# Kernel optimization log

Measured on AMD Instinct MI355X. Metric: run time of the kernel, lower is better.

The kernel has to match this reference:

```python
"""Hybrid decoder trunk (2 layers) with Hymba-style parallel head groups.

Each layer: RMSNorm -> ONE combined input projection whose columns are partitioned
among three causal token mixers running in parallel on the same normalised input:
  A) multi-head latent attention (low-rank compressed q and kv, decoupled rotary key),
  B) differential attention (two softmax maps per head, difference weights the values,
     learned lambda, per-head RMSNorm scaled by (1 - lambda_init)),
  C) sliding-window (128) grouped-query attention with learned per-head sinks, in banded
     128-position blocks.
Head-group outputs are concatenated and passed through ONE output projection, added to the
residual; then RMSNorm -> dense SwiGLU FFN -> residual. A single T5 relative-position bias
table (32 causal log buckets x heads of B and C) is shared by both layers. 16 learned meta
tokens are prepended (positions 0..15) in a leading 128-slot block (slots 16..127 are
masked padding), so real tokens start exactly on a block boundary; they are dropped at the end.

Inputs: x (BATCH, SEQ, D_MODEL) float32 plus parameters (see setup_inputs).
Output: (BATCH, SEQ, D_MODEL).
"""
import math
import jax, jax.numpy as jnp
from jax import lax

D_MODEL = 1024
BATCH = 4
SEQ = 8192
DEPTH = 2

N_META = 16
BLK = 128
META_BLK = BLK

MLA_HEADS = 6
MLA_Q_RANK = 256
MLA_KV_RANK = 128
MLA_NOPE = 64
MLA_ROPE = 32
MLA_V = 64
ROPE_THETA = 10000.0

DIFF_HEADS = 4
DIFF_QK = 32
DIFF_V = 2 * DIFF_QK

SWA_HEADS = 6
SWA_KV_HEADS = 2
SWA_HD = 64
WINDOW = 128

REL_BUCKETS = 32
REL_MAX_DIST = 128
N_BIAS_HEADS = DIFF_HEADS + SWA_HEADS

D_FF = -(-(8 * D_MODEL) // (3 * 256)) * 256
NEG_INF = -1e30

IN_WIDTHS = (MLA_Q_RANK, MLA_KV_RANK, MLA_ROPE,
             DIFF_HEADS * 2 * DIFF_QK, DIFF_HEADS * 2 * DIFF_QK, DIFF_HEADS * DIFF_V,
             SWA_HEADS * SWA_HD, SWA_KV_HEADS * SWA_HD, SWA_KV_HEADS * SWA_HD)
D_IN = sum(IN_WIDTHS)
IN_OFFSETS = tuple(sum(IN_WIDTHS[:i + 1]) for i in range(len(IN_WIDTHS) - 1))
D_MIX = MLA_HEADS * MLA_V + DIFF_HEADS * DIFF_V + SWA_HEADS * SWA_HD


def rms_norm(x, g, eps=1e-6):
    xf = x.astype(jnp.float32)
    y = xf * lax.rsqrt(jnp.mean(xf * xf, axis=-1, keepdims=True) + eps)
    return (y * g.astype(jnp.float32)).astype(x.dtype)


def rotate(x, cos, sin):
    x1, x2 = jnp.split(x, 2, axis=-1)
    return jnp.concatenate([x1 * cos - x2 * sin, x2 * cos + x1 * sin], axis=-1)


def t5_bucket(q_pos, k_pos):
    """Causal T5 bucket of distance n = q_pos - k_pos >= 0."""
    n = jnp.maximum(q_pos - k_pos, 0)
    max_exact = REL_BUCKETS // 2
    nf = jnp.maximum(n, max_exact).astype(jnp.float32)
    large = max_exact + (jnp.log(nf / max_exact) / math.log(REL_MAX_DIST / max_exact)
                         * (REL_BUCKETS - max_exact)).astype(jnp.int32)
    large = jnp.minimum(large, REL_BUCKETS - 1)
    return jnp.where(n < max_exact, n, large)


def masked_softmax(logits, mask):
    z = jnp.where(mask, logits.astype(jnp.float32), NEG_INF)
    return jax.nn.softmax(z, axis=-1)


def mla_mixer(c_q, c_kv, k_rope, q_norm, w_qb, kv_norm, w_kvb, cos, sin, idx, valid):
    B, L, _ = c_q.shape
    q = (rms_norm(c_q, q_norm) @ w_qb).reshape(B, L, MLA_HEADS, MLA_NOPE + MLA_ROPE)
    q_nope = q[..., :MLA_NOPE]
    q_rot = rotate(q[..., MLA_NOPE:], cos[None, :, None], sin[None, :, None])
    kv = (rms_norm(c_kv, kv_norm) @ w_kvb).reshape(B, L, MLA_HEADS, MLA_NOPE + MLA_V)
    k_nope, v = kv[..., :MLA_NOPE], kv[..., MLA_NOPE:]
    k_rot = rotate(k_rope, cos[None], sin[None])
    scale = (MLA_NOPE + MLA_ROPE) ** -0.5

    def one_block(i):
        s = i * BLK
        qn = lax.dynamic_slice_in_dim(q_nope, s, BLK, axis=1)
        qr = lax.dynamic_slice_in_dim(q_rot, s, BLK, axis=1)
        logits = (jnp.einsum('bqhd,bkhd->bhqk', qn, k_nope)
                  + jnp.einsum('bqhd,bkd->bhqk', qr, k_rot)) * scale
        q_idx = s + jnp.arange(BLK)
        mask = (idx[None, :] <= q_idx[:, None]) & valid[None, :]
        p = masked_softmax(logits, mask).astype(v.dtype)
        return jnp.einsum('bhqk,bkhd->bqhd', p, v)

    out = lax.map(one_block, jnp.arange(L // BLK))
    return out.transpose(1, 0, 2, 3, 4).reshape(B, L, MLA_HEADS * MLA_V)


def diff_mixer(q, k, v, lam_p, sub_g, lam_init, bias_tab, pos, idx, valid):
    B, L, _ = q.shape
    q = q.reshape(B, L, DIFF_HEADS, 2, DIFF_QK)
    k = k.reshape(B, L, DIFF_HEADS, 2, DIFF_QK)
    v = v.reshape(B, L, DIFF_HEADS, DIFF_V)
    lp = lam_p.astype(jnp.float32)
    lam = jnp.exp(jnp.sum(lp[0] * lp[1])) - jnp.exp(jnp.sum(lp[2] * lp[3])) + lam_init
    scale = DIFF_QK ** -0.5

    def one_block(i):
        s = i * BLK
        qb = lax.dynamic_slice_in_dim(q, s, BLK, axis=1)
        q_idx = s + jnp.arange(BLK)
        q_pos = lax.dynamic_slice_in_dim(pos, s, BLK)
        bias = bias_tab[t5_bucket(q_pos[:, None], pos[None, :])]
        bias = bias.transpose(2, 0, 1).astype(jnp.float32)
        logits = jnp.einsum('bqhcd,bkhcd->bchqk', qb, k).astype(jnp.float32) * scale + bias[None, None]
        mask = (idx[None, :] <= q_idx[:, None]) & valid[None, :]
        p = masked_softmax(logits, mask)
        attn = (p[:, 0] - lam * p[:, 1]).astype(v.dtype)
        return jnp.einsum('bhqk,bkhd->bqhd', attn, v)

    out = lax.map(one_block, jnp.arange(L // BLK))
    out = out.transpose(1, 0, 2, 3, 4).reshape(B, L, DIFF_HEADS, DIFF_V)
    out = rms_norm(out, sub_g) * (1.0 - lam_init)
    return out.reshape(B, L, DIFF_HEADS * DIFF_V)


def swa_mixer(q, k, v, sinks, bias_tab, pos, real):
    B, L, _ = q.shape
    nb = L // BLK
    G, R = SWA_KV_HEADS, SWA_HEADS // SWA_KV_HEADS
    qb = q.reshape(B, nb, BLK, G, R, SWA_HD)
    kb = k.reshape(B, nb, BLK, G, SWA_HD)
    vb = v.reshape(B, nb, BLK, G, SWA_HD)

    def band(t, meta):
        prev = jnp.concatenate([t[:, :1], t[:, :-1]], axis=1)
        meta_b = jnp.broadcast_to(meta[:, None], (B, nb) + meta.shape[1:])
        return jnp.concatenate([meta_b, prev, t], axis=2)

    keys = band(kb, k.reshape(B, L, G, SWA_HD)[:, :N_META])
    vals = band(vb, v.reshape(B, L, G, SWA_HD)[:, :N_META])
    K = N_META + 2 * BLK
    blk = jnp.arange(nb)
    ar = jnp.arange(BLK)
    q_idx = blk[:, None] * BLK + ar[None, :]
    prev_idx = jnp.maximum(blk - 1, 0)[:, None] * BLK + ar[None, :]
    k_idx = jnp.concatenate([jnp.broadcast_to(jnp.arange(N_META), (nb, N_META)), prev_idx, q_idx], axis=1)
    in_band = jnp.arange(K) >= N_META
    q_pos, k_pos = pos[q_idx], pos[k_idx]
    causal = k_idx[:, None, :] <= q_idx[:, :, None]
    window_ok = (q_pos[:, :, None] - k_pos[:, None, :]) < WINDOW
    mask = causal & jnp.where(in_band[None, None, :], real[k_idx][:, None, :] & window_ok, True)
    bias = bias_tab[t5_bucket(q_pos[:, :, None], k_pos[:, None, :])]
    bias = bias.transpose(0, 3, 1, 2).reshape(nb, G, R, BLK, K).astype(jnp.float32)
    logits = jnp.einsum('bnqgrd,bnkgd->bngrqk', qb, keys).astype(jnp.float32) * (SWA_HD ** -0.5) + bias[None]
    logits = jnp.where(mask[None, :, None, None], logits, NEG_INF)
    sink = sinks.astype(jnp.float32).reshape(G, R)[None, None, :, :, None, None]
    m = jnp.maximum(jnp.max(logits, axis=-1, keepdims=True), sink)
    p = jnp.exp(logits - m)
    p = p / (jnp.sum(p, axis=-1, keepdims=True) + jnp.exp(sink - m))
    out = jnp.einsum('bngrqk,bnkgd->bnqgrd', p.astype(v.dtype), vals)
    return out.reshape(B, L, SWA_HEADS * SWA_HD)


def setup_inputs(seed: int = 0) -> dict:
    key = jax.random.key(seed)
    ks = jax.random.split(key, 20)
    n = jax.random.normal
    f32 = jnp.float32
    return {
        "x": n(ks[0], (BATCH, SEQ, D_MODEL), f32),
        "meta_tokens": n(ks[1], (N_META, D_MODEL), f32),
        "rel_bias": 0.5 * n(ks[2], (REL_BUCKETS, N_BIAS_HEADS), f32),
        "attn_norm": 1.0 + 0.02 * n(ks[3], (DEPTH, D_MODEL), f32),
        "w_in": n(ks[4], (DEPTH, D_MODEL, D_IN), f32) * D_MODEL ** -0.5,
        "mla_q_norm": 1.0 + 0.02 * n(ks[5], (DEPTH, MLA_Q_RANK), f32),
        "mla_w_qb": n(ks[6], (DEPTH, MLA_Q_RANK, MLA_HEADS * (MLA_NOPE + MLA_ROPE)), f32) * MLA_Q_RANK ** -0.5,
        "mla_kv_norm": 1.0 + 0.02 * n(ks[7], (DEPTH, MLA_KV_RANK), f32),
        "mla_w_kvb": n(ks[8], (DEPTH, MLA_KV_RANK, MLA_HEADS * (MLA_NOPE + MLA_V)), f32) * MLA_KV_RANK ** -0.5,
        "diff_lambda": 0.1 * n(ks[9], (DEPTH, 4, DIFF_QK), f32),
        "diff_subln": 1.0 + 0.02 * n(ks[10], (DEPTH, DIFF_V), f32),
        "swa_sinks": n(ks[11], (DEPTH, SWA_HEADS), f32),
        "w_out": n(ks[12], (DEPTH, D_MIX, D_MODEL), f32) * D_MIX ** -0.5,
        "ffn_norm": 1.0 + 0.02 * n(ks[13], (DEPTH, D_MODEL), f32),
        "w_gate": n(ks[14], (DEPTH, D_MODEL, D_FF), f32) * D_MODEL ** -0.5,
        "w_up": n(ks[15], (DEPTH, D_MODEL, D_FF), f32) * D_MODEL ** -0.5,
        "w_down": n(ks[16], (DEPTH, D_FF, D_MODEL), f32) * D_FF ** -0.5,
        "final_norm": 1.0 + 0.02 * n(ks[17], (D_MODEL,), f32),
    }


def reference(x, meta_tokens, rel_bias, attn_norm, w_in, mla_q_norm, mla_w_qb, mla_kv_norm, mla_w_kvb,
              diff_lambda, diff_subln, swa_sinks, w_out, ffn_norm, w_gate, w_up, w_down, final_norm):
    B = x.shape[0]
    meta = jnp.broadcast_to(meta_tokens.astype(x.dtype)[None], (B, N_META, D_MODEL))
    pad = jnp.zeros((B, META_BLK - N_META, D_MODEL), x.dtype)
    h = jnp.concatenate([meta, pad, x], axis=1)
    L = h.shape[1]
    idx = jnp.arange(L)
    real = idx >= META_BLK
    valid = real | (idx < N_META)
    pos = jnp.where(real, idx - META_BLK + N_META, jnp.minimum(idx, N_META - 1))
    inv_freq = ROPE_THETA ** (-jnp.arange(0, MLA_ROPE, 2, dtype=jnp.float32) / MLA_ROPE)
    ang = pos.astype(jnp.float32)[:, None] * inv_freq[None, :]
    cos, sin = jnp.cos(ang).astype(x.dtype), jnp.sin(ang).astype(x.dtype)
    bias_b, bias_c = rel_bias[:, :DIFF_HEADS], rel_bias[:, DIFF_HEADS:]

    for l in range(DEPTH):
        hn = rms_norm(h, attn_norm[l])
        proj = hn @ w_in[l]
        c_q, c_kv, k_rope, dq, dk, dv, sq, sk, sv = jnp.split(proj, IN_OFFSETS, axis=-1)
        y_a = mla_mixer(c_q, c_kv, k_rope, mla_q_norm[l], mla_w_qb[l], mla_kv_norm[l], mla_w_kvb[l],
                        cos, sin, idx, valid)
        lam_init = 0.8 - 0.6 * math.exp(-0.3 * l)
        y_b = diff_mixer(dq, dk, dv, diff_lambda[l], diff_subln[l], lam_init, bias_b, pos, idx, valid)
        y_c = swa_mixer(sq, sk, sv, swa_sinks[l], bias_c, pos, real)
        h = h + jnp.concatenate([y_a, y_b, y_c], axis=-1) @ w_out[l]
        hn = rms_norm(h, ffn_norm[l])
        h = h + (jax.nn.silu(hn @ w_gate[l]) * (hn @ w_up[l])) @ w_down[l]

    h = rms_norm(h, final_norm)
    return h[:, META_BLK:]
```

## Files before the change

### kernel.hip

```cpp
#include <hip/hip_runtime.h>
#include <hip/hip_cooperative_groups.h>
#include <cstdio>
#include <cstdint>
namespace cg = cooperative_groups;

typedef unsigned short bf16_t;
typedef short bf16x8 __attribute__((ext_vector_type(8)));
typedef float f32x4 __attribute__((ext_vector_type(4)));
typedef float f32x16 __attribute__((ext_vector_type(16)));
typedef unsigned u32x2 __attribute__((ext_vector_type(2)));
typedef unsigned u32x4 __attribute__((ext_vector_type(4)));
#define LAS __attribute__((address_space(3)))
typedef LAS unsigned char* ldsp_t;

constexpr int DM = 1024, SEQ = 8192, E = 8256  , NREAL = 32768, ROWS = 33024  ;
constexpr int DFF = 2816, N_IN = 2048, N_GU = 5632;
constexpr float LOG2E = 1.4426950408889634f;
constexpr float QSC_A = 0.10206207261596575f * LOG2E;
constexpr float QSC_D = 0.17677669529663687f * LOG2E;
constexpr float QSC_S = 0.125f * LOG2E;
constexpr float NEG = -1e30f;

constexpr size_t WS_CTL = 0;
constexpr size_t WS_ROPE = 4096;
// ... 206 lines not shown
    f32x4* p0 = (f32x4*)p; f32x4* p1 = (f32x4*)(p + 16); f32x4* p2 = (f32x4*)(p + 128); f32x4* p3 = (f32x4*)(p + 144);
    const f32x4 h0 = *p0, h1 = *p1, h2 = *p2, h3 = *p3;
    *p0 = h0 + a; *p1 = h1 + b; *p2 = h2 + c; *p3 = h3 + d;
  }
};

__device__ __forceinline__ float silu_mul(float g, float u) { return g * __builtin_amdgcn_rcpf(1.0f + __builtin_amdgcn_exp2f(-g * LOG2E)) * u; }
struct EpiGU {
  bf16_t* act;
  __device__ __forceinline__ void operator()(int row, int cb, int fq, f32x4 g0, f32x4 g1, f32x4 u0, f32x4 u1) const {
    bf16_t* p = act + (size_t)row * DFF + (cb >> 8) * 128 + (cb & 255) + fq * 4; f32x4 o0, o1;
#pragma unroll
    for (int j = 0; j < 4; ++j) { o0[j] = silu_mul(g0[j], u0[j]); o1[j] = silu_mul(g1[j], u1[j]); }
    store4bf(p, o0); store4bf(p + 16, o1);
  }
};

template <class Epi>
__device__ __forceinline__ void gemm_phase(const bf16_t* A, int lda, const bf16_t* Bt, int ldb, int M, int N, int K, Epi& epi) {
  const int nM = M / BM, nN = N / BM;
  for (int i = 0;; ++i) {
    int pm, pn; if (!tile_order(nM, nN, (long)i * gridDim.x + blockIdx.x, pm, pn)) break;
    gemm_tile(A, lda, Bt, ldb, K, pm * BM, pn * BM, epi);
  }
}

__device__ __forceinline__ void up_phase(const bf16_t* cqkv, const bf16_t* wqb, const bf16_t* wkvb, EpiUp& epi) {
  const int tid = ltid(), wid = tid >> 6, lane = tid & 63;
  for (int i = 0;; ++i) {
    int pm, pn; if (!tile_order(ROWS / BM, 6, (long)i * gridDim.x + blockIdx.x, pm, pn)) break;
    const int brow = pm * BM; const bool isq = pn < 3;
    LAS float* rsb = (LAS float*)(lds_raw + RS_OFF);
    for (int rr = 0; rr < 32; ++rr) {
      const int row = brow + wid * 32 + rr; float ss;
      if (isq) { const u32x2 w = *(const u32x2*)(cqkv + (size_t)row * 512 + lane * 4);
        const float a = bf2f(w.x & 0xffff), b = bf2f(w.x >> 16), c = bf2f(w.y & 0xffff), d = bf2f(w.y >> 16); ss = a * a + b * b + c * c + d * d; }
      else { const unsigned w = *(const unsigned*)(cqkv + (size_t)row * 512 + 256 + lane * 2); const float a = bf2f(w & 0xffff), b = bf2f(w >> 16); ss = a * a + b * b; }
      ss = wave_sum(ss);
      if (lane == 0) rsb[wid * 32 + rr] = rsqrtf(ss * (isq ? 1.0f / 256.0f : 1.0f / 128.0f) + 1e-6f);
    }
    epi.brow = brow;
    if (isq) gemm_tile(cqkv, 512, wqb, 256, 256, brow, pn * BM, epi);
    else {
      struct Shift { EpiUp* e; __device__ __forceinline__ void operator()(int row, int cb, int fq, f32x4 a, f32x4 b, f32x4 c, f32x4 d) const { (*e)(row, cb + 768, fq, a, b, c, d); } } sh{&epi};
      gemm_tile(cqkv + 256, 512, wkvb, 256, 256, brow, (pn - 3) * BM, sh);
    }
  }
}

__device__ __forceinline__ void norm_phase(const float* H, const float* g, bf16_t* HN) {
  const int lane = ltid() & 63, gw = blockIdx.x * 8 + (ltid() >> 6), nw = gridDim.x * 8;
  f32x4 gv[4];
#pragma unroll
  for (int i = 0; i < 4; ++i) gv[i] = *(const f32x4*)(g + lane * 4 + 256 * i);
  for (int row = gw; row < ROWS; row += nw) {
    const float* p = H + (size_t)row * DM + lane * 4; f32x4 v[4]; float ss = 0.f;
#pragma unroll
    for (int i = 0; i < 4; ++i) { v[i] = *(const f32x4*)(p + 256 * i); ss += v[i][0] * v[i][0] + v[i][1] * v[i][1] + v[i][2] * v[i][2] + v[i][3] * v[i][3]; }
    ss = wave_sum(ss); const float rs = rsqrtf(ss * (1.0f / 1024.0f) + 1e-6f);
    bf16_t* q = HN + (size_t)row * DM + lane * 4;
#pragma unroll
    for (int i = 0; i < 4; ++i) store4bf(q + 256 * i, v[i] * rs * gv[i]);
  }
}
__device__ __forceinline__ void init_phase(const float* x, const float* meta, const float* g, float* H, bf16_t* HN) {
  const int lane = ltid() & 63, gw = blockIdx.x * 8 + (ltid() >> 6), nw = gridDim.x * 8;
  f32x4 gv[4];
#pragma unroll
  for (int i = 0; i < 4; ++i) gv[i] = *(const f32x4*)(g + lane * 4 + 256 * i);
  for (int row = gw; row < ROWS; row += nw) {
    const float* p = row < NREAL ? x + (size_t)row * DM : meta + (size_t)((row - NREAL) & 15) * DM; const bool live = row < NREAL + 64;
    p += lane * 4; f32x4 v[4]; float ss = 0.f;
#pragma unroll
    for (int i = 0; i < 4; ++i) { v[i] = live ? *(const f32x4*)(p + 256 * i) : (f32x4){0.f, 0.f, 0.f, 0.f}; ss += v[i][0] * v[i][0] + v[i][1] * v[i][1] + v[i][2] * v[i][2] + v[i][3] * v[i][3]; }
    ss = wave_sum(ss); const float rs = rsqrtf(ss * (1.0f / 1024.0f) + 1e-6f);
    float* hq = H + (size_t)row * DM + lane * 4; bf16_t* q = HN + (size_t)row * DM + lane * 4;
#pragma unroll
    for (int i = 0; i < 4; ++i) { *(f32x4*)(hq + 256 * i) = v[i]; store4bf(q + 256 * i, v[i] * rs * gv[i]); }
  }
}
__device__ __forceinline__ void final_phase(const float* H, const float* g, float* out) {
  const int lane = ltid() & 63, gw = blockIdx.x * 8 + (ltid() >> 6), nw = gridDim.x * 8;
  f32x4 gv[4];
#pragma unroll
  for (int i = 0; i < 4; ++i) gv[i] = *(const f32x4*)(g + lane * 4 + 256 * i);
  for (int row = gw; row < NREAL; row += nw) {
    const float* p = H + (size_t)row * DM + lane * 4; f32x4 v[4]; float ss = 0.f;
#pragma unroll
    for (int i = 0; i < 4; ++i) { v[i] = *(const f32x4*)(p + 256 * i); ss += v[i][0] * v[i][0] + v[i][1] * v[i][1] + v[i][2] * v[i][2] + v[i][3] * v[i][3]; }
    ss = wave_sum(ss); const float rs = rsqrtf(ss * (1.0f / 1024.0f) + 1e-6f);
    float* q = out + (size_t)row * DM + lane * 4;
#pragma unroll
    for (int i = 0; i < 4; ++i) *(f32x4*)(q + 256 * i) = v[i] * rs * gv[i];
  }
}

__device__ __forceinline__ int rowmap(int id, int n) { return id == 0 ? n : id == 1 ? (n < 416 ? n : n + 96) : id == 2 ? ((n >> 7) * 256 + (n & 127)) : ((n >> 7) * 256 + 128 + (n & 127)); }
__device__ __forceinline__ void wt_job(const float* __restrict__ W, int K, int N, bf16_t* __restrict__ Wt, int ldo, int mapid, const float* __restrict__ gain, int rot) {
  LAS float* tile = (LAS float*)lds_raw;
  const int tid = ltid(), ntk = K / 64, ntn = N / 32, tot = ntk * ntn;
  const int vb = (blockIdx.x + rot) % gridDim.x;
  for (int t = vb; t < tot; t += gridDim.x) {
    const int k0 = (t % ntk) * 64, n0 = (t / ntk) * 32;
    { const int n = tid & 31, kk = tid >> 5;
#pragma unroll
      for (int i = 0; i < 4; ++i) { const int k = kk + 16 * i; float v = W[(size_t)(k0 + k) * N + n0 + n]; if (gain) v *= gain[k0 + k]; tile[n * 65 + k] = v; } }
    __syncthreads();
    if (tid < 256) { const int n = tid >> 3, kc = tid & 7; LAS const float* s = tile + n * 65 + kc * 8; u32x4 w;
      w.x = cvt_pk_bf16(s[0], s[1]); w.y = cvt_pk_bf16(s[2], s[3]); w.z = cvt_pk_bf16(s[4], s[5]); w.w = cvt_pk_bf16(s[6], s[7]);
      *(u32x4*)(Wt + (size_t)rowmap(mapid, n0 + n) * ldo + k0 + kc * 8) = w; }
    __syncthreads();
  }
}
__device__ __forceinline__ void zero_rows(bf16_t* p, int rows, int rowelems, int ld) {
  const int cpr = rowelems / 8, tot = rows * cpr;
  for (int i = blockIdx.x * 512 + ltid(); i < tot; i += gridDim.x * 512) { const int r = i / cpr, c = i % cpr; *(u32x4*)(p + (size_t)r * ld + c * 8) = (u32x4){0u, 0u, 0u, 0u}; }
}

__device__ __forceinline__ void prologue(const Params& P) {
  unsigned char* ws = P.ws; const int tid = ltid();
  if (blockIdx.x == 0 && tid < 64) {
    unsigned* ctl = (unsigned*)(ws + WS_CTL);
    if (tid < 8) ctl[tid] = 0u;
#pragma unroll
    for (int l = 0; l < 2; ++l) {
      const float* lp = P.dlam + l * 128; float v = tid < 32 ? lp[tid] * lp[32 + tid] : lp[64 + tid - 32] * lp[96 + tid - 32];
      v += __shfl_xor(v, 16); v += __shfl_xor(v, 8); v += __shfl_xor(v, 4); v += __shfl_xor(v, 2); v += __shfl_xor(v, 1);
      const float s01 = __shfl(v, 0), s23 = __shfl(v, 32); const float li = l == 0 ? 0.2f : 0.35550906f;
      if (tid == 0) ((float*)ctl)[8 + l] = __expf(s01) - __expf(s23) + li;
    }
  }
  { float2* rope = (float2*)(ws + WS_ROPE);
    for (int i = blockIdx.x * 512 + tid; i < 8208 * 16; i += gridDim.x * 512) { const float ang = (float)(i >> 4) * INVF[i & 15]; float s, c; sincosf(ang, &s, &c); rope[i] = make_float2(c, s); } }
  for (int l = 0; l < 2; ++l) {
    bf16_t* win = (bf16_t*)(ws + WS_WIN) + (size_t)l * N_IN * 1024; bf16_t* wqb = (bf16_t*)(ws + WS_WQB) + (size_t)l * 768 * 256; bf16_t* wkvb = (bf16_t*)(ws + WS_WKVB) + (size_t)l * 768 * 256;
    wt_job(P.w_in + (size_t)l * 1024 * 1824, 1024, 1824, win, 1024, 1, nullptr, 0);
    wt_job(P.w_gate + (size_t)l * 1024 * DFF, 1024, DFF, (bf16_t*)(ws + WS_WGU) + (size_t)l * N_GU * 1024, 1024, 2, nullptr, 144);
    wt_job(P.w_up + (size_t)l * 1024 * DFF, 1024, DFF, (bf16_t*)(ws + WS_WGU) + (size_t)l * N_GU * 1024, 1024, 3, nullptr, 16);
    wt_job(P.w_down + (size_t)l * DFF * 1024, DFF, 1024, (bf16_t*)(ws + WS_WDN) + (size_t)l * 1024 * DFF, DFF, 0, nullptr, 144);
    wt_job(P.w_out + (size_t)l * 1024 * 1024, 1024, 1024, (bf16_t*)(ws + WS_WOUT) + (size_t)l * 1024 * 1024, 1024, 0, nullptr, 16);
    wt_job(P.w_qb + (size_t)l * 256 * 576, 256, 576, wqb, 256, 0, P.q_norm + l * 256, 16);
    wt_job(P.w_kvb + (size_t)l * 128 * 768, 128, 768, wkvb, 256, 0, P.kv_norm + l * 128, 88);
    zero_rows(win + 416 * 1024, 96, 1024, 1024); zero_rows(win + 1920 * 1024, 128, 1024, 1024);
    zero_rows(wqb + 576 * 256, 192, 256, 256); zero_rows(wkvb + 128, 768, 128, 256);
  }
  zero_rows((bf16_t*)(ws + WS_KA) + 16 * 96, 24, 48 * 96, E * 96); zero_rows((bf16_t*)(ws + WS_VTA) + 16, 24 * 64, 48, E);
  zero_rows((bf16_t*)(ws + WS_KD) + 16 * 64, 16, 48 * 64, E * 64); zero_rows((bf16_t*)(ws + WS_VTD) + 16, 16 * 64, 48, E);
  zero_rows((bf16_t*)(ws + WS_KS) + 16 * 64, 8, 48 * 64, E * 64); zero_rows((bf16_t*)(ws + WS_VTS) + 16, 8 * 64, 48, E);
  init_phase(P.x, P.meta, P.attn_norm, (float*)(ws + WS_H), (bf16_t*)(ws + WS_HN));
}

struct SM { float m, l; f32x16 o0, o1; };

template <int MODE>
__device__ __forceinline__ void softmax_pv(f32x16& s0, f32x16& s1, SM& st, ldsp_t vb, LAS const float* tab, int t, int e_q, int posq, int hh, int r, bool lookup, bool need_mask, float cfar) {
  const int ekb = 64 * t + 8 * hh, koff = t == 0 ? 0 : 48, klim = t == 0 ? 16 : 0x7fffffff;
  if (MODE != 0) {
    if (lookup) {
#pragma unroll
      for (int i = 0; i < 16; ++i) { const int ek = ekb + (i & 7) + 16 * (i >> 3); int n0 = posq - (ek - koff), n1 = n0 - 32; n0 = min(max(n0, 0), 128); n1 = min(max(n1, 0), 128); s0[i] += tab[n0]; s1[i] += tab[n1]; }
    } else {
#pragma unroll
      for (int i = 0; i < 16; ++i) { s0[i] += cfar; s1[i] += cfar; }
    }
  }
  if (need_mask) {
#pragma unroll
    for (int i = 0; i < 16; ++i) { const int ek0 = ekb + (i & 7) + 16 * (i >> 3), ek1 = ek0 + 32;
      const bool v0 = (ek0 <= e_q) && (ek0 < klim) && (MODE != 2 || t == 0 || (e_q - ek0 < 128));
      const bool v1 = (ek1 <= e_q) && (ek1 < klim) && (MODE != 2 || t == 0 || (e_q - ek1 < 128));
      s0[i] = v0 ? s0[i] : NEG; s1[i] = v1 ? s1[i] : NEG; }
  }
  float zmax = NEG;
#pragma unroll
  for (int i = 0; i < 16; ++i) zmax = fmaxf(zmax, fmaxf(s0[i], s1[i]));
  zmax = fmaxf(zmax, __shfl_xor(zmax, 32));
  const float mn = fmaxf(st.m, zmax), alpha = __builtin_amdgcn_exp2f(st.m - mn); st.m = mn;
  float ls = 0.f;
#pragma unroll
  for (int i = 0; i < 16; ++i) { s0[i] = __builtin_amdgcn_exp2f(s0[i] - mn); s1[i] = __builtin_amdgcn_exp2f(s1[i] - mn); ls += s0[i] + s1[i]; }
  st.l = st.l * alpha + ls;
#pragma unroll
  for (int i = 0; i < 16; ++i) { st.o0[i] *= alpha; st.o1[i] *= alpha; }
  bf16x8 pf[2][2];
#pragma unroll
  for (int s2 = 0; s2 < 2; ++s2) {
    u32x4 w0, w1;
    w0.x = cvt_pk_bf16(s0[8 * s2 + 0], s0[8 * s2 + 1]); w0.y = cvt_pk_bf16(s0[8 * s2 + 2], s0[8 * s2 + 3]); w0.z = cvt_pk_bf16(s0[8 * s2 + 4], s0[8 * s2 + 5]); w0.w = cvt_pk_bf16(s0[8 * s2 + 6], s0[8 * s2 + 7]);
    w1.x = cvt_pk_bf16(s1[8 * s2 + 0], s1[8 * s2 + 1]); w1.y = cvt_pk_bf16(s1[8 * s2 + 2], s1[8 * s2 + 3]); w1.z = cvt_pk_bf16(s1[8 * s2 + 4], s1[8 * s2 + 5]); w1.w = cvt_pk_bf16(s1[8 * s2 + 6], s1[8 * s2 + 7]);
    pf[0][s2] = __builtin_bit_cast(bf16x8, w0); pf[1][s2] = __builtin_bit_cast(bf16x8, w1);
  }
#pragma unroll
  for (int kb = 0; kb < 2; ++kb)
#pragma unroll
    for (int s2 = 0; s2 < 2; ++s2) {
      const bf16x8 a0 = *(LAS const bf16x8*)(vb + r * 144 + (kb * 32 + s2 * 16 + hh * 8) * 2);
      const bf16x8 a1 = *(LAS const bf16x8*)(vb + (32 + r) * 144 + (kb * 32 + s2 * 16 + hh * 8) * 2);
      st.o0 = __builtin_amdgcn_mfma_f32_32x32x16_bf16(a0, pf[kb][s2], st.o0, 0, 0, 0);
      st.o1 = __builtin_amdgcn_mfma_f32_32x32x16_bf16(a1, pf[kb][s2], st.o1, 0, 0, 0);
    }
}

template <int MODE>
__device__ __forceinline__ void attn_item(const Params& P, int layer, int b, int h, int map, int qb) {
  constexpr int DK = MODE == 0 ? 96 : (MODE == 1 ? 32 : 64), KLD = MODE == 0 ? 96 : 64, NST = DK / 16, KSTR = DK * 2 + 16, CPR = DK / 8, KBUF = 64 * KSTR, VBUF = 64 * 144, BUFSZ = KBUF + VBUF;
  constexpr int NCH = 64 * CPR + 512, NLD = (NCH + 511) / 512;
  unsigned char* ws = P.ws;
  const int tid = ltid(), w = tid >> 6, lane = tid & 63, r = lane & 31, hh = lane >> 5;
  const ldsp_t lds = (ldsp_t)lds_raw;
  LAS float* tab = (LAS float*)(lds + 2 * BUFSZ);
  const bf16_t *qp, *kp, *vp; int bcol = 0;
  if (MODE == 0) { qp = (const bf16_t*)(ws + WS_QA) + (size_t)(b * 6 + h) * E * 96; kp = (const bf16_t*)(ws + WS_KA) + (size_t)(b * 6 + h) * E * 96; vp = (const bf16_t*)(ws + WS_VTA) + (size_t)(b * 6 + h) * 64 * E; }
  else if (MODE == 1) { qp = (const bf16_t*)(ws + WS_QD) + (size_t)(b * 4 + h) * E * 64 + map * 32; kp = (const bf16_t*)(ws + WS_KD) + (size_t)(b * 4 + h) * E * 64 + map * 32; vp = (const bf16_t*)(ws + WS_VTD) + (size_t)(b * 4 + h) * 64 * E; bcol = h; }
  else { const int g = h / 3; qp = (const bf16_t*)(ws + WS_QS) + (size_t)(b * 6 + h) * E * 64; kp = (const bf16_t*)(ws + WS_KS) + (size_t)(b * 2 + g) * E * 64; vp = (const bf16_t*)(ws + WS_VTS) + (size_t)(b * 2 + g) * 64 * E; bcol = 4 + h; }
  const bool meta = qb < 0;
  const int eq0 = meta ? 0 : 64 + 256 * qb + 32 * w, e_q = eq0 + r;
  const bool active = !meta || w == 0, qvalid = !meta || (w == 0 && r < 16);
  const int posq = pos_of_e(e_q);
  if (MODE != 0) { if (tid < 129) tab[tid] = P.rel_bias[T5B[tid] * 10 + bcol] * LOG2E; }
  bf16x8 qf[NST];
#pragma unroll
  for (int s = 0; s < NST; ++s) qf[s] = qvalid ? *(const bf16x8*)(qp + (size_t)e_q * KLD + s * 16 + hh * 8) : (bf16x8){0, 0, 0, 0, 0, 0, 0, 0};
  int tstart = 1, ntl;
  if (meta) ntl = 1; else if (MODE == 2) { tstart = max(1, 4 * qb - 1); ntl = 4 * qb + 6 - tstart; } else ntl = 4 * qb + 5;
  SM sa;
  sa.m = NEG; sa.l = 0.f;
#pragma unroll
  for (int i = 0; i < 16; ++i) { sa.o0[i] = 0.f; sa.o1[i] = 0.f; }
  if (MODE == 2) { sa.m = P.sinks[layer * 6 + h] * LOG2E; sa.l = hh == 0 ? 1.f : 0.f; }
  float cfar = 0.f; if (MODE == 1) cfar = P.rel_bias[31 * 10 + bcol] * LOG2E;
  u32x4 stg[NLD];
  auto issue = [&](int t) {
#pragma unroll
    for (int u = 0; u < NLD; ++u) { const int c = tid + 512 * u;
      if (c < 64 * CPR) { const int row = c / CPR, cc = c % CPR; stg[u] = *(const u32x4*)(kp + (size_t)(64 * t + row) * KLD + cc * 8); }
      else if (c < NCH) { const int c2 = c - 64 * CPR, row = c2 >> 3, cc = c2 & 7; stg[u] = *(const u32x4*)(vp + (size_t)row * E + 64 * t + cc * 8); } }
  };
  auto commit = [&](int bufi) {
    const ldsp_t kb_ = lds + bufi * BUFSZ;
#pragma unroll
    for (int u = 0; u < NLD; ++u) { const int c = tid + 512 * u;
      if (c < 64 * CPR) { const int row = c / CPR, cc = c % CPR; *(LAS u32x4*)(kb_ + row * KSTR + cc * 16) = stg[u]; }
      else if (c < NCH) { const int c2 = c - 64 * CPR, row = c2 >> 3, cc = c2 & 7; *(LAS u32x4*)(kb_ + KBUF + row * 144 + cc * 16) = stg[u]; } }
  };
  issue(0); commit(0);
  __syncthreads();
  const int pr = (r & 0x13) | ((r & 4) << 1) | ((r & 8) >> 1);
  for (int i = 0; i < ntl; ++i) {
    const int t = i == 0 ? 0 : tstart + i - 1;
    if (i + 1 < ntl) issue(tstart + i);
    bool skip = !active;
    if (t > 0) { if (64 * t > eq0 + 31) skip = true; if (MODE == 2 && eq0 - (64 * t + 63) >= 128) skip = true; }
    if (!skip) {
      const ldsp_t kbuf = lds + (i & 1) * BUFSZ, vbuf = kbuf + KBUF;
      const bool need_mask = t == 0 || (64 * t + 63 > eq0) || (MODE == 2 && (eq0 + 31 - 64 * t >= 128));
      const bool lookup = MODE != 0 && (t == 0 || MODE == 2 || (eq0 - (64 * t + 63) < 128));
      f32x16 s0, s1;
#pragma unroll
      for (int q = 0; q < 16; ++q) { s0[q] = 0.f; s1[q] = 0.f; }
#pragma unroll
      for (int s = 0; s < NST; ++s) {
        const bf16x8 a0 = *(LAS const bf16x8*)(kbuf + pr * KSTR + s * 32 + hh * 16);
        const bf16x8 a1 = *(LAS const bf16x8*)(kbuf + (32 + pr) * KSTR + s * 32 + hh * 16);
        s0 = __builtin_amdgcn_mfma_f32_32x32x16_bf16(a0, qf[s], s0, 0, 0, 0);
        s1 = __builtin_amdgcn_mfma_f32_32x32x16_bf16(a1, qf[s], s1, 0, 0, 0);
      }
      softmax_pv<MODE>(s0, s1, sa, vbuf, tab, t, e_q, posq, hh, r, lookup, need_mask, cfar);
    }
    if (i + 1 < ntl) commit((i + 1) & 1);
    __syncthreads();
  }
  const float la = sa.l + __shfl_xor(sa.l, 32), ia = 1.0f / la;
  if (qvalid) {
    const int row = meta ? NREAL + 16 * b + e_q : b * SEQ + (e_q - 64);
    if (MODE == 1) {
      float* yp = (float*)(ws + WS_DTMP) + ((size_t)map * ROWS + row) * 256 + h * 64 + 4 * hh;
#pragma unroll
      for (int g = 0; g < 4; ++g) {
        *(f32x4*)(yp + 8 * g) = (f32x4){sa.o0[4 * g] * ia, sa.o0[4 * g + 1] * ia, sa.o0[4 * g + 2] * ia, sa.o0[4 * g + 3] * ia};
        *(f32x4*)(yp + 32 + 8 * g) = (f32x4){sa.o1[4 * g] * ia, sa.o1[4 * g + 1] * ia, sa.o1[4 * g + 2] * ia, sa.o1[4 * g + 3] * ia};
      }
    } else {
      const int ycol = MODE == 0 ? h * 64 : 640 + h * 64;
      bf16_t* yp = (bf16_t*)(ws + WS_HN) + (size_t)row * DM + ycol + 4 * hh;
#pragma unroll
      for (int g = 0; g < 4; ++g) {
        store4bf(yp + 8 * g, (f32x4){sa.o0[4 * g] * ia, sa.o0[4 * g + 1] * ia, sa.o0[4 * g + 2] * ia, sa.o0[4 * g + 3] * ia});
        store4bf(yp + 32 + 8 * g, (f32x4){sa.o1[4 * g] * ia, sa.o1[4 * g + 1] * ia, sa.o1[4 * g + 2] * ia, sa.o1[4 * g + 3] * ia});
      }
    }
  }
}

constexpr int N_BIG = 32 * 56, N_SWA = 32 * 24, N_META = 80, N_ITEMS = N_BIG + N_SWA + N_META;
__device__ __forceinline__ void attn_phase(const Params& P, int layer) {
  unsigned* ctr = (unsigned*)(P.ws + WS_CTL) + layer;
  LAS volatile int* slot = (LAS volatile int*)(lds_raw + SLOT_OFF);
  for (;;) {
    __syncthreads();
    if (ltid() == 0) *slot = (int)atomicAdd(ctr, 1u);
    __syncthreads();
    const int idx = *slot;
    if (idx >= N_ITEMS) break;
    if (idx < N_BIG) { const int qb = 31 - idx / 56, j = idx % 56;
      if (j < 32) { if (EN & 16) attn_item<1>(P, layer, j >> 3, (j >> 1) & 3, j & 1, qb); } else { if (EN & 8) attn_item<0>(P, layer, (j - 32) / 6, (j - 32) % 6, 0, qb); } }
    else if (idx < N_BIG + N_SWA) { const int j = idx - N_BIG, qb = j / 24, rem = j % 24; if (EN & 32) attn_item<2>(P, layer, rem / 6, rem % 6, 0, qb); }
    else { const int j = idx - N_BIG - N_SWA;
      if (j < 24) { if (EN & 8) attn_item<0>(P, layer, j / 6, j % 6, 0, -1); } else if (j < 56) { const int k = j - 24; if (EN & 16) attn_item<1>(P, layer, k >> 3, (k >> 1) & 3, k & 1, -1); } else { const int k = j - 56; if (EN & 32) attn_item<2>(P, layer, k / 6, k % 6, 0, -1); } }
  }
}

__device__ __forceinline__ void diff_combine(const Params& P, int layer) {
  const int lane = ltid() & 63, gw = blockIdx.x * 8 + (ltid() >> 6), nw = gridDim.x * 8;
  const float lam = ((const float*)(P.ws + WS_CTL))[8 + layer], li = layer == 0 ? 0.2f : 0.35550906f;
  const f32x4 g = *(const f32x4*)(P.subln + layer * 64 + (lane & 15) * 4);
  const float* d0 = (const float*)(P.ws + WS_DTMP); const float* d1 = d0 + (size_t)ROWS * 256;
  for (int row = gw; row < NREAL + 64; row += nw) {
    const f32x4 a = *(const f32x4*)(d0 + (size_t)row * 256 + lane * 4), b = *(const f32x4*)(d1 + (size_t)row * 256 + lane * 4);
    f32x4 y = a - b * lam;
    float ss = y[0] * y[0] + y[1] * y[1] + y[2] * y[2] + y[3] * y[3];
    ss += __shfl_xor(ss, 8); ss += __shfl_xor(ss, 4); ss += __shfl_xor(ss, 2); ss += __shfl_xor(ss, 1);
    const float rs = rsqrtf(ss * (1.0f / 64.0f) + 1e-6f) * (1.0f - li);
    store4bf((bf16_t*)(P.ws + WS_HN) + (size_t)row * DM + 384 + lane * 4, y * rs * g);
  }
}

__global__ void __launch_bounds__(512) mega(Params P) {
  cg::grid_group grid = cg::this_grid();
  unsigned char* ws = P.ws;
  if (EN & 1) prologue(P);
  grid.sync();
  float* H = (float*)(ws + WS_H); bf16_t* HN = (bf16_t*)(ws + WS_HN); bf16_t* CQKV = (bf16_t*)(ws + WS_CQKV);
  const float2* rope = (const float2*)(ws + WS_ROPE);
  for (int l = 0; l < 2; ++l) {
    if (l > 0) { norm_phase(H, P.attn_norm + l * DM, HN); grid.sync(); }
    { EpiIn e; e.cqkv = CQKV; e.ka = (bf16_t*)(ws + WS_KA); e.qd = (bf16_t*)(ws + WS_QD); e.kd = (bf16_t*)(ws + WS_KD); e.vtd = (bf16_t*)(ws + WS_VTD);
      e.qs = (bf16_t*)(ws + WS_QS); e.ks = (bf16_t*)(ws + WS_KS); e.vts = (bf16_t*)(ws + WS_VTS); e.rope = rope;
      if (EN & 2) gemm_phase(HN, DM, (const bf16_t*)(ws + WS_WIN) + (size_t)l * N_IN * 1024, 1024, ROWS, N_IN, 1024, e); }
    grid.sync();
    { EpiUp e; e.qa = (bf16_t*)(ws + WS_QA); e.ka = (bf16_t*)(ws + WS_KA); e.vta = (bf16_t*)(ws + WS_VTA); e.rope = rope; e.brow = 0;
      if (EN & 4) up_phase(CQKV, (const bf16_t*)(ws + WS_WQB) + (size_t)l * 768 * 256, (const bf16_t*)(ws + WS_WKVB) + (size_t)l * 768 * 256, e); }
    grid.sync();
    attn_phase(P, l);
    grid.sync();
    diff_combine(P, l);
    grid.sync();
    if (EN & 64) { EpiResid e; e.H = H; gemm_phase(HN, DM, (const bf16_t*)(ws + WS_WOUT) + (size_t)l * 1024 * 1024, 1024, ROWS, 1024, 1024, e); }
    grid.sync();
    norm_phase(H, P.ffn_norm + l * DM, HN);
    grid.sync();
    if (EN & 128) { EpiGU e; e.act = (bf16_t*)(ws + WS_ACT); gemm_phase(HN, DM, (const bf16_t*)(ws + WS_WGU) + (size_t)l * N_GU * 1024, 1024, ROWS, N_GU, 1024, e); }
    grid.sync();
    if (EN & 256) { EpiResid e; e.H = H; gemm_phase((const bf16_t*)(ws + WS_ACT), DFF, (const bf16_t*)(ws + WS_WDN) + (size_t)l * 1024 * DFF, DFF, ROWS, 1024, DFF, e); }
    grid.sync();
  }
  final_phase(H, P.final_norm, P.out);
}

extern "C" void kernel_launch(void* const* d_in, const int* in_sizes, int n_in, void* d_out, int out_size, void* d_ws, size_t ws_size, hipStream_t stream) {
  static int grid_blocks = 0;
  if (!grid_blocks) {
    int dev = 0, cus = 0, per_cu = 0;
    (void)hipGetDevice(&dev);
    (void)hipDeviceGetAttribute(&cus, hipDeviceAttributeMultiprocessorCount, dev);
    (void)hipFuncSetAttribute((const void*)mega, hipFuncAttributeMaxDynamicSharedMemorySize, LDS_BYTES);
    (void)hipOccupancyMaxActiveBlocksPerMultiprocessor(&per_cu, (const void*)mega, 512, LDS_BYTES);
    if (per_cu < 1) per_cu = 1;
    grid_blocks = cus * per_cu;
    if (ws_size < WS_END) { fprintf(stderr, "workspace too small: %zu < %zu\n", ws_size, (size_t)WS_END); }
  }
  Params p{};
  const float** pp = (const float**)&p;
  for (int i = 0; i < 18; ++i) pp[i] = (const float*)d_in[i];
  p.out = (float*)d_out; p.ws = (unsigned char*)d_ws;
  void* args[] = {&p};
  hipError_t e = hipLaunchCooperativeKernel((const void*)mega, dim3(grid_blocks), dim3(512), args, LDS_BYTES, stream);
  if (e != hipSuccess) fprintf(stderr, "cooperative launch failed: %s (grid %d)\n", hipGetErrorString(e), grid_blocks);
}
```

Measured before the change: 4.938 ms.

## Software-pipeline attention QK^T one tile ahead of softmax-PV with split K/V buffers

Restructures the attention tile loop so the QK^T MFMAs for the next key tile are issued while the softmax and PV of the current tile run, using two ping-ponged score register sets and K prefetched two tiles ahead. K and V get separate double buffers, so each loads on its own schedule. It also specializes softmax_pv via template flags for mask and bias lookup, folds the far-bias constant into the score init, uses v_max3 for the row max, and adds sched_group_barrier hints to interleave LDS reads with MFMAs. In exchange, register pressure rises from the extra score accumulators, which may lower occupancy.

```diff
diff --git a/kernel.hip b/kernel.hip
--- a/kernel.hip
+++ b/kernel.hip
@@ -382,28 +382,16 @@
 
 struct SM { float m, l; f32x16 o0, o1; };
 
-template <int MODE>
-__device__ __forceinline__ void softmax_pv(f32x16& s0, f32x16& s1, SM& st, ldsp_t vb, LAS const float* tab, int t, int e_q, int posq, int hh, int r, bool lookup, bool need_mask, float cfar) {
-  const int ekb = 64 * t + 8 * hh, koff = t == 0 ? 0 : 48, klim = t == 0 ? 16 : 0x7fffffff;
-  if (MODE != 0) {
-    if (lookup) {
-#pragma unroll
-      for (int i = 0; i < 16; ++i) { const int ek = ekb + (i & 7) + 16 * (i >> 3); int n0 = posq - (ek - koff), n1 = n0 - 32; n0 = min(max(n0, 0), 128); n1 = min(max(n1, 0), 128); s0[i] += tab[n0]; s1[i] += tab[n1]; }
-    } else {
-#pragma unroll
-      for (int i = 0; i < 16; ++i) { s0[i] += cfar; s1[i] += cfar; }
-    }
-  }
-  if (need_mask) {
-#pragma unroll
-    for (int i = 0; i < 16; ++i) { const int ek0 = ekb + (i & 7) + 16 * (i >> 3), ek1 = ek0 + 32;
-      const bool v0 = (ek0 <= e_q) && (ek0 < klim) && (MODE != 2 || t == 0 || (e_q - ek0 < 128));
-      const bool v1 = (ek1 <= e_q) && (ek1 < klim) && (MODE != 2 || t == 0 || (e_q - ek1 < 128));
-      s0[i] = v0 ? s0[i] : NEG; s1[i] = v1 ? s1[i] : NEG; }
-  }
-  float zmax = NEG;
-#pragma unroll
-  for (int i = 0; i < 16; ++i) zmax = fmaxf(zmax, fmaxf(s0[i], s1[i]));
+__device__ __forceinline__ float max3f(float a, float b, float c) { float r; asm("v_max3_f32 %0, %1, %2, %3" : "=v"(r) : "v"(a), "v"(b), "v"(c)); return r; }
+
+__device__ __forceinline__ void softmax_core(f32x16& s0, f32x16& s1, SM& st, ldsp_t vb, int hh, int r) {
+  float zmax = max3f(s0[0], s0[1], s0[2]);
+#pragma unroll
+  for (int k = 0; k < 6; ++k) zmax = max3f(zmax, s0[3 + 2 * k], s0[4 + 2 * k]);
+  zmax = max3f(zmax, s0[15], s1[0]);
+#pragma unroll
+  for (int k = 0; k < 7; ++k) zmax = max3f(zmax, s1[1 + 2 * k], s1[2 + 2 * k]);
+  zmax = fmaxf(zmax, s1[15]);
   zmax = fmaxf(zmax, __shfl_xor(zmax, 32));
   const float mn = fmaxf(st.m, zmax), alpha = __builtin_amdgcn_exp2f(st.m - mn); st.m = mn;
   float ls = 0.f;
@@ -429,16 +417,40 @@
       st.o0 = __builtin_amdgcn_mfma_f32_32x32x16_bf16(a0, pf[kb][s2], st.o0, 0, 0, 0);
       st.o1 = __builtin_amdgcn_mfma_f32_32x32x16_bf16(a1, pf[kb][s2], st.o1, 0, 0, 0);
     }
+  __builtin_amdgcn_sched_group_barrier(0x100, 4, 1);
+  __builtin_amdgcn_sched_group_barrier(0x8, 2, 1); __builtin_amdgcn_sched_group_barrier(0x100, 2, 1);
+  __builtin_amdgcn_sched_group_barrier(0x8, 2, 1); __builtin_amdgcn_sched_group_barrier(0x100, 2, 1);
+  __builtin_amdgcn_sched_group_barrier(0x8, 4, 1);
+}
+
+template <int MODE, bool lookup, int MK>
+__device__ __forceinline__ void softmax_pv(f32x16& s0, f32x16& s1, SM& st, ldsp_t vb, LAS const float* tab, int t, int e_q, int posq, int hh, int r, bool mask_rt) {
+  const bool need_mask = MK == 1 || (MK == 2 && mask_rt);
+  const int ekb = 64 * t + 8 * hh, koff = t == 0 ? 0 : 48, klim = t == 0 ? 16 : 0x7fffffff;
+  if (MODE != 0) {
+    if (lookup) {
+#pragma unroll
+      for (int i = 0; i < 16; ++i) { const int ek = ekb + (i & 7) + 16 * (i >> 3); int n0 = posq - (ek - koff), n1 = n0 - 32; n0 = min(max(n0, 0), 128); n1 = min(max(n1, 0), 128); s0[i] += tab[n0]; s1[i] += tab[n1]; }
+    }
+  }
+  if (need_mask) {
+#pragma unroll
+    for (int i = 0; i < 16; ++i) { const int ek0 = ekb + (i & 7) + 16 * (i >> 3), ek1 = ek0 + 32;
+      const bool v0 = (ek0 <= e_q) && (ek0 < klim) && (MODE != 2 || t == 0 || (e_q - ek0 < 128));
+      const bool v1 = (ek1 <= e_q) && (ek1 < klim) && (MODE != 2 || t == 0 || (e_q - ek1 < 128));
+      s0[i] = v0 ? s0[i] : NEG; s1[i] = v1 ? s1[i] : NEG; }
+  }
+  softmax_core(s0, s1, st, vb, hh, r);
 }
 
 template <int MODE>
 __device__ __forceinline__ void attn_item(const Params& P, int layer, int b, int h, int map, int qb) {
-  constexpr int DK = MODE == 0 ? 96 : (MODE == 1 ? 32 : 64), KLD = MODE == 0 ? 96 : 64, NST = DK / 16, KSTR = DK * 2 + 16, CPR = DK / 8, KBUF = 64 * KSTR, VBUF = 64 * 144, BUFSZ = KBUF + VBUF;
-  constexpr int NCH = 64 * CPR + 512, NLD = (NCH + 511) / 512;
+  constexpr int DK = MODE == 0 ? 96 : (MODE == 1 ? 32 : 64), KLD = MODE == 0 ? 96 : 64, NST = DK / 16, KSTR = DK * 2 + 16, CPR = DK / 8, KBUF = 64 * KSTR, VBUF = 64 * 144;
+  constexpr int NKC = 64 * CPR, NLK = (NKC + 511) / 512;
   unsigned char* ws = P.ws;
   const int tid = ltid(), w = tid >> 6, lane = tid & 63, r = lane & 31, hh = lane >> 5;
   const ldsp_t lds = (ldsp_t)lds_raw;
-  LAS float* tab = (LAS float*)(lds + 2 * BUFSZ);
+  LAS float* tab = (LAS float*)(lds + 2 * KBUF + 2 * VBUF);
   const bf16_t *qp, *kp, *vp; int bcol = 0;
   if (MODE == 0) { qp = (const bf16_t*)(ws + WS_QA) + (size_t)(b * 6 + h) * E * 96; kp = (const bf16_t*)(ws + WS_KA) + (size_t)(b * 6 + h) * E * 96; vp = (const bf16_t*)(ws + WS_VTA) + (size_t)(b * 6 + h) * 64 * E; }
   else if (MODE == 1) { qp = (const bf16_t*)(ws + WS_QD) + (size_t)(b * 4 + h) * E * 64 + map * 32; kp = (const bf16_t*)(ws + WS_KD) + (size_t)(b * 4 + h) * E * 64 + map * 32; vp = (const bf16_t*)(ws + WS_VTD) + (size_t)(b * 4 + h) * 64 * E; bcol = h; }
@@ -459,47 +471,65 @@
   for (int i = 0; i < 16; ++i) { sa.o0[i] = 0.f; sa.o1[i] = 0.f; }
   if (MODE == 2) { sa.m = P.sinks[layer * 6 + h] * LOG2E; sa.l = hh == 0 ? 1.f : 0.f; }
   float cfar = 0.f; if (MODE == 1) cfar = P.rel_bias[31 * 10 + bcol] * LOG2E;
-  u32x4 stg[NLD];
-  auto issue = [&](int t) {
-#pragma unroll
-    for (int u = 0; u < NLD; ++u) { const int c = tid + 512 * u;
-      if (c < 64 * CPR) { const int row = c / CPR, cc = c % CPR; stg[u] = *(const u32x4*)(kp + (size_t)(64 * t + row) * KLD + cc * 8); }
-      else if (c < NCH) { const int c2 = c - 64 * CPR, row = c2 >> 3, cc = c2 & 7; stg[u] = *(const u32x4*)(vp + (size_t)row * E + 64 * t + cc * 8); } }
+  u32x4 stK[NLK], stV;
+  auto issueK = [&](int t) {
+#pragma unroll
+    for (int u = 0; u < NLK; ++u) { const int c = tid + 512 * u; if (c < NKC) { const int row = c / CPR, cc = c % CPR; stK[u] = *(const u32x4*)(kp + (size_t)(64 * t + row) * KLD + cc * 8); } }
   };
-  auto commit = [&](int bufi) {
-    const ldsp_t kb_ = lds + bufi * BUFSZ;
-#pragma unroll
-    for (int u = 0; u < NLD; ++u) { const int c = tid + 512 * u;
-      if (c < 64 * CPR) { const int row = c / CPR, cc = c % CPR; *(LAS u32x4*)(kb_ + row * KSTR + cc * 16) = stg[u]; }
-      else if (c < NCH) { const int c2 = c - 64 * CPR, row = c2 >> 3, cc = c2 & 7; *(LAS u32x4*)(kb_ + KBUF + row * 144 + cc * 16) = stg[u]; } }
+  auto issueV = [&](int t) { const int row = tid >> 3, cc = tid & 7; stV = *(const u32x4*)(vp + (size_t)row * E + 64 * t + cc * 8); };
+  auto commitK = [&](int bufi) {
+#pragma unroll
+    for (int u = 0; u < NLK; ++u) { const int c = tid + 512 * u; if (c < NKC) { const int row = c / CPR, cc = c % CPR; *(LAS u32x4*)(lds + bufi * KBUF + row * KSTR + cc * 16) = stK[u]; } }
   };
-  issue(0); commit(0);
+  auto commitV = [&](int bufi) { const int row = tid >> 3, cc = tid & 7; *(LAS u32x4*)(lds + 2 * KBUF + bufi * VBUF + row * 144 + cc * 16) = stV; };
+  auto tile_of = [&](int i) { return i == 0 ? 0 : tstart + i - 1; };
+  auto skipf = [&](int t) { bool sk = !active; if (t > 0) { if (64 * t > eq0 + 31) sk = true; if (MODE == 2 && eq0 - (64 * t + 63) >= 128) sk = true; } return sk; };
+  const int pr = (r & 0x13) | ((r & 4) << 1) | ((r & 8) >> 1);
+  auto lookf = [&](int t) { return MODE != 0 && (t == 0 || MODE == 2 || (eq0 - (64 * t + 63) < 128)); };
+  auto qk = [&](f32x16& s0, f32x16& s1, int bufi, int t) {
+    const ldsp_t kbuf = lds + bufi * KBUF;
+    const float init = (MODE == 1 && !lookf(t)) ? cfar : 0.f;
+#pragma unroll
+    for (int q = 0; q < 16; ++q) { s0[q] = init; s1[q] = init; }
+#pragma unroll
+    for (int s = 0; s < NST; ++s) {
+      const bf16x8 a0 = *(LAS const bf16x8*)(kbuf + pr * KSTR + s * 32 + hh * 16);
+      const bf16x8 a1 = *(LAS const bf16x8*)(kbuf + (32 + pr) * KSTR + s * 32 + hh * 16);
+      s0 = __builtin_amdgcn_mfma_f32_32x32x16_bf16(a0, qf[s], s0, 0, 0, 0);
+      s1 = __builtin_amdgcn_mfma_f32_32x32x16_bf16(a1, qf[s], s1, 0, 0, 0);
+    }
+    __builtin_amdgcn_sched_group_barrier(0x100, 4, 0);
+#pragma unroll
+    for (int s = 0; s < NST - 2; ++s) { __builtin_amdgcn_sched_group_barrier(0x8, 2, 0); __builtin_amdgcn_sched_group_barrier(0x100, 2, 0); }
+    __builtin_amdgcn_sched_group_barrier(0x8, 4, 0);
+  };
+  issueK(0); issueV(0); commitK(0); commitV(0);
+  if (ntl > 1) { issueK(tile_of(1)); commitK(1); }
   __syncthreads();
-  const int pr = (r & 0x13) | ((r & 4) << 1) | ((r & 8) >> 1);
-  for (int i = 0; i < ntl; ++i) {
-    const int t = i == 0 ? 0 : tstart + i - 1;
-    if (i + 1 < ntl) issue(tstart + i);
-    bool skip = !active;
-    if (t > 0) { if (64 * t > eq0 + 31) skip = true; if (MODE == 2 && eq0 - (64 * t + 63) >= 128) skip = true; }
-    if (!skip) {
-      const ldsp_t kbuf = lds + (i & 1) * BUFSZ, vbuf = kbuf + KBUF;
-      const bool need_mask = t == 0 || (64 * t + 63 > eq0) || (MODE == 2 && (eq0 + 31 - 64 * t >= 128));
-      const bool lookup = MODE != 0 && (t == 0 || MODE == 2 || (eq0 - (64 * t + 63) < 128));
-      f32x16 s0, s1;
-#pragma unroll
-      for (int q = 0; q < 16; ++q) { s0[q] = 0.f; s1[q] = 0.f; }
-#pragma unroll
-      for (int s = 0; s < NST; ++s) {
-        const bf16x8 a0 = *(LAS const bf16x8*)(kbuf + pr * KSTR + s * 32 + hh * 16);
-        const bf16x8 a1 = *(LAS const bf16x8*)(kbuf + (32 + pr) * KSTR + s * 32 + hh * 16);
-        s0 = __builtin_amdgcn_mfma_f32_32x32x16_bf16(a0, qf[s], s0, 0, 0, 0);
-        s1 = __builtin_amdgcn_mfma_f32_32x32x16_bf16(a1, qf[s], s1, 0, 0, 0);
-      }
-      softmax_pv<MODE>(s0, s1, sa, vbuf, tab, t, e_q, posq, hh, r, lookup, need_mask, cfar);
-    }
-    if (i + 1 < ntl) commit((i + 1) & 1);
-    __syncthreads();
-  }
+  f32x16 sA0, sA1, sB0, sB1;
+  if (!skipf(0)) qk(sA0, sA1, 0, 0);
+  __syncthreads();
+#define ATT_STEP(i, C0, C1, N0, N1) { \
+    const int t = tile_of(i); const bool has1 = (i) + 1 < ntl, has2 = (i) + 2 < ntl; const int tn = has1 ? tile_of((i) + 1) : 0; \
+    if (has2) issueK(tile_of((i) + 2)); if (has1) issueV(tn); \
+    const bool sk = skipf(t), skn = !has1 || skipf(tn); \
+    const bool need_mask = t == 0 || (64 * t + 63 > eq0) || (MODE == 2 && (eq0 + 31 - 64 * t >= 128)); \
+    const bool lookup = lookf(t); \
+    const ldsp_t vbuf = lds + 2 * KBUF + ((i) & 1) * VBUF; \
+    if (!skn) qk(N0, N1, ((i) + 1) & 1, tn); \
+    if (!sk) { \
+      if (MODE == 0) softmax_pv<MODE, false, 2>(C0, C1, sa, vbuf, tab, t, e_q, posq, hh, r, need_mask); \
+      else if (MODE == 2) softmax_pv<MODE, true, 2>(C0, C1, sa, vbuf, tab, t, e_q, posq, hh, r, need_mask); \
+      else if (need_mask) softmax_pv<MODE, true, 1>(C0, C1, sa, vbuf, tab, t, e_q, posq, hh, r, true); \
+      else if (lookup) softmax_pv<MODE, true, 0>(C0, C1, sa, vbuf, tab, t, e_q, posq, hh, r, false); \
+      else softmax_pv<MODE, false, 0>(C0, C1, sa, vbuf, tab, t, e_q, posq, hh, r, false); } \
+    if (has2) commitK((i) & 1); if (has1) commitV(((i) + 1) & 1); \
+    __syncthreads(); }
+  for (int i = 0; i < ntl; i += 2) {
+    ATT_STEP(i, sA0, sA1, sB0, sB1)
+    if (i + 1 < ntl) ATT_STEP(i + 1, sB0, sB1, sA0, sA1)
+  }
+#undef ATT_STEP
   const float la = sa.l + __shfl_xor(sa.l, 32), ia = 1.0f / la;
   if (qvalid) {
     const int row = meta ? NREAL + 16 * b + e_q : b * SEQ + (e_q - 64);
```

Measured after the change: 4.850 ms. No clear change (-1.8%).
